# Kernel optimization log

Measured on AMD Instinct MI355X. Metric: run time of the kernel, lower is better.

## Reference

```python
import jax, jax.numpy as jnp
from jax import lax
import numpy as np

D_MODEL = 1024
BATCH = 4
SEQ = 4096
DEPTH = 1
DEC_BATCH = 128
DEC_SEQ = 4
PAST_LEN = 16384

N_HEADS_A = 8
N_KV_A = 2
HD_A = 64
GROUP_A = N_HEADS_A // N_KV_A
WINDOW = 128
BLOCK = WINDOW
ROPE_THETA = 500000.0
ROPE_DIM = HD_A // 4
N_HEADS_R = 4
DK_R = 128
DV_R = 256
RET_CHUNK = 128
RET_THETA = 10000.0
D_FF = 3 * D_MODEL
CONV_W = 3
EPS = 1e-6
NEG_INF = -1e30

Q_A = N_HEADS_A * HD_A
KV_A = N_KV_A * HD_A
QK_R = N_HEADS_R * DK_R
V_R = N_HEADS_R * DV_R
D_IN = Q_A + 2 * KV_A + 2 * QK_R + 2 * V_R + 2 * D_MODEL


def split_points():
    sizes = [Q_A, KV_A, KV_A, QK_R, QK_R, V_R, V_R, D_MODEL, D_MODEL]
    return np.cumsum(sizes)[:-1].tolist()


def rms_norm(x, g):
    xf = x.astype(jnp.float32)
    xf = xf * lax.rsqrt(jnp.mean(xf * xf, axis=-1, keepdims=True) + EPS)
    return (xf * g.astype(jnp.float32)).astype(x.dtype)


def head_rms(x):
    return x * lax.rsqrt(jnp.mean(x * x, axis=-1, keepdims=True) + EPS)


def rope_partial(x, pos):
    half = ROPE_DIM // 2
    inv = 1.0 / (ROPE_THETA ** (jnp.arange(half, dtype=jnp.float32) / half))
    ang = pos.astype(jnp.float32)[:, None] * inv[None, :]
    cos = jnp.cos(ang)[:, None, :]
    sin = jnp.sin(ang)[:, None, :]
    xr = x[..., :ROPE_DIM].astype(jnp.float32)
    x1, x2 = xr[..., :half], xr[..., half:]
    rot = jnp.concatenate([x1 * cos - x2 * sin, x2 * cos + x1 * sin], axis=-1)
    return jnp.concatenate([rot.astype(x.dtype), x[..., ROPE_DIM:]], axis=-1)


def rope_ret(x, pos):
    ang = 1.0 / (RET_THETA ** jnp.linspace(0.0, 1.0, DK_R // 2, dtype=jnp.float32))
    ang = jnp.repeat(ang, 2)
    th = pos.astype(jnp.float32)[:, None] * ang[None, :]
    cos = jnp.cos(th)[:, None, :]
    sin = jnp.sin(th)[:, None, :]
    x1 = x[..., ::2]
    x2 = x[..., 1::2]
    rot = jnp.stack([-x2, x1], axis=-1).reshape(x.shape)
    return x * cos + rot * sin


def window_attn(q, k, v, qpos, kpos, sinks):
    B, Tq = q.shape[0], q.shape[1]
    qg = q.reshape(B, Tq, N_KV_A, GROUP_A, HD_A)
    s = jnp.einsum('bqkgd,bskd->bkgqs', qg, k).astype(jnp.float32) * (HD_A ** -0.5)
    valid = ((kpos[None, :] <= qpos[:, None])
             & (kpos[None, :] > qpos[:, None] - WINDOW)
             & (kpos[None, :] >= 0))
    s = jnp.where(valid, s, NEG_INF)
    sink = jnp.broadcast_to(sinks.astype(jnp.float32).reshape(N_KV_A, GROUP_A, 1, 1),
                            s.shape[:-1] + (1,))
    p = jax.nn.softmax(jnp.concatenate([s, sink], axis=-1), axis=-1)[..., :-1]
    o = jnp.einsum('bkgqs,bskd->bqkgd', p.astype(v.dtype), v)
    return o.reshape(B, Tq, N_HEADS_A * HD_A)


def banded_window_attn(q, k, v, pos, sinks):
    B, T = q.shape[0], q.shape[1]
    nb = T // BLOCK
    qb = q.reshape(B, nb, BLOCK, N_HEADS_A, HD_A)
    kb = k.reshape(B, nb, BLOCK, N_KV_A, HD_A)
    vb = v.reshape(B, nb, BLOCK, N_KV_A, HD_A)
    pad = ((0, 0), (1, 0), (0, 0), (0, 0), (0, 0))
    kband = jnp.concatenate([jnp.pad(kb, pad)[:, :-1], kb], axis=2)
    vband = jnp.concatenate([jnp.pad(vb, pad)[:, :-1], vb], axis=2)
    qpos = pos.reshape(nb, BLOCK)
    kpos = jnp.concatenate([qpos - BLOCK, qpos], axis=-1)
    o = jax.vmap(window_attn, in_axes=(1, 1, 1, 0, 0, None), out_axes=1)(
        qb, kband, vband, qpos, kpos, sinks)
    return o.reshape(B, T, N_HEADS_A * HD_A)


def ret_log_decay():
    return jnp.log1p(-jnp.exp2(-5.0 - jnp.arange(N_HEADS_R, dtype=jnp.float32)))


def retention_chunk(q, k, v, s0, log_g):
    L = q.shape[1]
    idx = jnp.arange(L, dtype=jnp.float32)
    diff = idx[:, None] - idx[None, :]
    dmask = jnp.where(diff >= 0, jnp.exp(log_g[:, None, None] * jnp.maximum(diff, 0.0)), 0.0)
    scores = jnp.einsum('bihd,bjhd->bhij', q, k) * dmask[None]
    inner = jnp.einsum('bhij,bjhe->bihe', scores, v)
    q_decay = jnp.exp(log_g[None, :] * (idx[:, None] + 1.0))
    cross = jnp.einsum('bihd,bhde->bihe', q, s0) * q_decay[None, :, :, None]
    k_decay = jnp.exp(log_g[None, :] * (L - 1.0 - idx[:, None]))
    s_new = (jnp.exp(log_g * L)[None, :, None, None] * s0
             + jnp.einsum('bjhd,bjhe->bhde', k * k_decay[None, :, :, None], v))
    return inner + cross, s_new


def retention(q, k, v, s0):
    B, T = q.shape[0], q.shape[1]
    c = RET_CHUNK if T % RET_CHUNK == 0 else T
    nc = T // c
    log_g = ret_log_decay()

    def to_chunks(a):
        return a.reshape((B, nc, c) + a.shape[2:]).swapaxes(0, 1)

    def step(s, qkv):
        o, s = retention_chunk(qkv[0], qkv[1], qkv[2], s, log_g)
        return s, o

    s_final, o = lax.scan(step, s0, (to_chunks(q), to_chunks(k), to_chunks(v)))
    o = o.swapaxes(0, 1).reshape(B, T, N_HEADS_R, DV_R)
    return o, s_final


def conv_ffn(xn, conv_ctx, w_up, conv_w, conv_b, w_down):
    T = xn.shape[1]
    u = xn @ w_up
    u_ext = jnp.concatenate([conv_ctx.astype(u.dtype), u], axis=1)
    c = conv_b
    for tap in range(CONV_W):
        c = c + u_ext[:, tap:tap + T] * conv_w[tap]
    a, b = jnp.split(c, 2, axis=-1)
    h = jax.nn.gelu(a, approximate=True) * b
    return h @ w_down, u_ext[:, -(CONV_W - 1):]


def trunk_layer(x, pos, ctx_k, ctx_v, ctx_pos, ret_s0, conv_ctx,
                w_in, sinks, w_a_proj, w_r_proj, w_o,
                g_pre_mix, g_post_mix, g_pre_ffn, g_post_ffn,
                w_up, conv_w, conv_b, w_down):
    B, T = x.shape[0], x.shape[1]
    xn = rms_norm(x, g_pre_mix)
    h = xn @ w_in
    q_a, k_a, v_a, q_r, k_r, v_r, gate_r, gm_a, gm_r = jnp.split(h, split_points(), axis=-1)
    q_a = rope_partial(q_a.reshape(B, T, N_HEADS_A, HD_A), pos)
    k_a = rope_partial(k_a.reshape(B, T, N_KV_A, HD_A), pos)
    v_a = v_a.reshape(B, T, N_KV_A, HD_A)
    if ctx_k is None:
        o_a = banded_window_attn(q_a, k_a, v_a, pos, sinks)
        new_k, new_v = k_a[:, -WINDOW:], v_a[:, -WINDOW:]
    else:
        k_all = jnp.concatenate([ctx_k.astype(k_a.dtype), k_a], axis=1)
        v_all = jnp.concatenate([ctx_v.astype(v_a.dtype), v_a], axis=1)
        kpos = jnp.concatenate([ctx_pos, pos])
        o_a = window_attn(q_a, k_all, v_all, pos, kpos, sinks)
        new_k, new_v = k_all[:, -WINDOW:], v_all[:, -WINDOW:]
    qr = rope_ret(q_r.reshape(B, T, N_HEADS_R, DK_R).astype(jnp.float32), pos)
    kr = rope_ret(k_r.reshape(B, T, N_HEADS_R, DK_R).astype(jnp.float32), pos) * (DK_R ** -0.5)
    vr = v_r.reshape(B, T, N_HEADS_R, DV_R).astype(jnp.float32)
    o_r, new_s = retention(qr, kr, vr, ret_s0.astype(jnp.float32))
    o_r = head_rms(o_r).reshape(B, T, V_R).astype(x.dtype)
    y_a = o_a @ w_a_proj
    y_r = (jax.nn.silu(gate_r) * o_r) @ w_r_proj
    mixed = (jax.nn.sigmoid(gm_a) * y_a + jax.nn.sigmoid(gm_r) * y_r) @ w_o
    x = x + rms_norm(mixed, g_post_mix)
    f, new_conv = conv_ffn(rms_norm(x, g_pre_ffn), conv_ctx, w_up, conv_w, conv_b, w_down)
    x = x + rms_norm(f, g_post_ffn)
    return x, new_k, new_v, new_s, new_conv


def setup_inputs(seed: int = 0) -> dict:
    key = jax.random.key(seed)
    ks = jax.random.split(key, 20)
    F2 = 2 * D_FF

    def nrm(k, shape, scale):
        return jax.random.normal(k, shape, jnp.float32) * scale

    return {
        'x_prompt': nrm(ks[0], (BATCH, SEQ, D_MODEL), 1.0),
        'x_sample': nrm(ks[1], (DEC_BATCH, DEC_SEQ, D_MODEL), 1.0),
        'cache_k': nrm(ks[2], (DEPTH, DEC_BATCH, WINDOW, N_KV_A, HD_A), 1.0),
        'cache_v': nrm(ks[3], (DEPTH, DEC_BATCH, WINDOW, N_KV_A, HD_A), 1.0),
        'state_ret': nrm(ks[4], (DEPTH, DEC_BATCH, N_HEADS_R, DK_R, DV_R), 0.3),
        'state_conv': nrm(ks[5], (DEPTH, DEC_BATCH, CONV_W - 1, F2), 1.0),
        'w_in': nrm(ks[6], (DEPTH, D_MODEL, D_IN), D_MODEL ** -0.5),
        'attn_sinks': nrm(ks[7], (DEPTH, N_HEADS_A), 0.5),
        'w_a_proj': nrm(ks[8], (DEPTH, Q_A, D_MODEL), Q_A ** -0.5),
        'w_r_proj': nrm(ks[9], (DEPTH, V_R, D_MODEL), V_R ** -0.5),
        'w_o': nrm(ks[10], (DEPTH, D_MODEL, D_MODEL), D_MODEL ** -0.5),
        'g_pre_mix': 1.0 + nrm(ks[11], (DEPTH, D_MODEL), 0.05),
        'g_post_mix': 1.0 + nrm(ks[12], (DEPTH, D_MODEL), 0.05),
        'g_pre_ffn': 1.0 + nrm(ks[13], (DEPTH, D_MODEL), 0.05),
        'g_post_ffn': 1.0 + nrm(ks[14], (DEPTH, D_MODEL), 0.05),
        'w_up': nrm(ks[15], (DEPTH, D_MODEL, F2), D_MODEL ** -0.5),
        'conv_w': nrm(ks[16], (DEPTH, CONV_W, F2), CONV_W ** -0.5),
        'conv_b': nrm(ks[17], (DEPTH, F2), 0.01),
        'w_down': nrm(ks[18], (DEPTH, D_FF, D_MODEL), D_FF ** -0.5),
    }


def reference(x_prompt, x_sample, cache_k, cache_v, state_ret, state_conv,
              w_in, attn_sinks, w_a_proj, w_r_proj, w_o,
              g_pre_mix, g_post_mix, g_pre_ffn, g_post_ffn,
              w_up, conv_w, conv_b, w_down):
    bp, tp = x_prompt.shape[0], x_prompt.shape[1]
    ts = x_sample.shape[1]
    pos_p = jnp.arange(tp, dtype=jnp.int32)
    pos_s = PAST_LEN + jnp.arange(ts, dtype=jnp.int32)
    ctx_pos = PAST_LEN - WINDOW + jnp.arange(WINDOW, dtype=jnp.int32)
    hp, hs = x_prompt, x_sample
    kp_l, vp_l, sp_l, cp_l = [], [], [], []
    ks_l, vs_l, ss_l, cs_l = [], [], [], []
    for l in range(DEPTH):
        w = (w_in[l], attn_sinks[l], w_a_proj[l], w_r_proj[l], w_o[l],
             g_pre_mix[l], g_post_mix[l], g_pre_ffn[l], g_post_ffn[l],
             w_up[l], conv_w[l], conv_b[l], w_down[l])
        ret0 = jnp.zeros((bp, N_HEADS_R, DK_R, DV_R), jnp.float32)
        conv0 = jnp.zeros((bp, CONV_W - 1, 2 * D_FF), x_prompt.dtype)
        hp, kp, vp, sp, cp = trunk_layer(hp, pos_p, None, None, None, ret0, conv0, *w)
        hs, kss, vss, sss, css = trunk_layer(hs, pos_s, cache_k[l], cache_v[l], ctx_pos,
                                             state_ret[l], state_conv[l], *w)
        kp_l.append(kp); vp_l.append(vp); sp_l.append(sp); cp_l.append(cp)
        ks_l.append(kss); vs_l.append(vss); ss_l.append(sss); cs_l.append(css)
    k_prompt = jnp.stack(kp_l)
    v_prompt = jnp.stack(vp_l)
    ret_prompt = jnp.stack(sp_l)
    conv_prompt = jnp.stack(cp_l)
    k_sample = jnp.stack(ks_l)
    v_sample = jnp.stack(vs_l)
    ret_sample = jnp.stack(ss_l)
    conv_sample = jnp.stack(cs_l)
    return (hp, hs, k_prompt, v_prompt, ret_prompt, conv_prompt,
            k_sample, v_sample, ret_sample, conv_sample)
```

## Files before the change

kernel.hip:

```cpp
#include <hip/hip_runtime.h>
#include <hip/hip_cooperative_groups.h>
#include <cstdio>
#include <cstdint>
#include <cmath>
namespace cg = cooperative_groups;
namespace pg8 {
#define PG8_LAS __attribute__((address_space(3)))
typedef unsigned short bf16_t;
typedef short bf16x8 __attribute__((ext_vector_type(8)));
typedef float f32x4 __attribute__((ext_vector_type(4)));
typedef unsigned u32x4 __attribute__((ext_vector_type(4)));
constexpr int BM = 256, BK = 64, HALF = 128, HTB = HALF * BK * 2  , STAGE_BYTES = 8 * HTB, NXCD = 8, WGM = 8;

__host__ __device__ __forceinline__ int lds_byte(int r, int c) { const int st = (r >> 4) * 2 + (c >> 5), rr = r & 15, cc = c & 31, ob = rr * 64 + cc * 2; return st * 1024 + (ob ^ (((ob >> 9) & 1) << 5)); }
__host__ __device__ __forceinline__ void stage_rc(int b, int& R, int& C) { const int st = b / 1024, sb = b % 1024, swz = sb ^ (((sb >> 9) & 1) << 5); R = (st >> 1) * 16 + swz / 64; C = (st & 1) * 32 + (swz % 64) / 2; }
__host__ __device__ __forceinline__ int perm32(int rho) { const int n = rho >> 4, i = rho & 15; return 8 * (i >> 2) + 4 * n + (i & 3); }

struct Unit { int pm, pn; };
struct Gemm { const bf16_t* A; const bf16_t* Bt; int M, N, K, lda; };

struct StaticOrder {
    int nM, nN, nwg, G, c;
    __host__ __device__ void init(int M, int N, int G_, int c_) { nM = M / BM; nN = N / BM; nwg = nM * nN; G = G_; c = c_; }
    __host__ __device__ bool next(int i, Unit& u) const {
// ... 264 lines not shown
        PG8_WAIT_V(6); PG8_BAR;
    }
    for (;;) {
        const bool has_next = S.next(ui + 1, nxt);
        const char* nA = has_next ? (const char*)g.A + (size_t)nxt.pm * tstepA : cA; const char* nB = has_next ? (const char*)g.Bt + (size_t)nxt.pn * tstepB : cB;
        for (int t = 0; t < nt; t += 2) {
            const bool last = (t == nt - 2);
            const char* a1 = cA + (size_t)(t + 1) * kstep;
            const char* a2 = last ? nA : cA + (size_t)(t + 2) * kstep; const char* b2 = last ? nB : cB + (size_t)(t + 2) * kstep;
            const char* a3 = a2 + kstep; const char* b3 = b2 + kstep;
            if (last && has_next) S.a_ready(nxt);
            if constexpr (SP2) {
            PG8_LDB(B0, 0, 0); PG8_LDB(B1, 0, 1); PG8_SCHED; PG8_LDA(At, 0, 0); PG8_STAGE(PG8_SA(1, 1), a1 + hstepA, voffA);
            PG8_WAIT_V(8); PG8_WAIT_L(0); PG8_BAR; PG8_MMA(0, 0, At, B0); PG8_MMA(0, 1, At, B1); PG8_BAR; PG8_SCHED;
            PG8_LDA(At, 0, 1); PG8_STAGE(PG8_SB(0, 0), b2, voffB); PG8_STAGE(PG8_SB(0, 1), b2 + hstepB, voffB); PG8_STAGE(PG8_SA(0, 0), a2, voffA);
            PG8_WAIT_V(8); PG8_WAIT_L(0); PG8_BAR; PG8_MMA(1, 0, At, B0); PG8_MMA(1, 1, At, B1); PG8_BAR; PG8_SCHED;
            PG8_LDB(B0, 1, 0); PG8_LDB(B1, 1, 1); PG8_SCHED; PG8_LDA(At, 1, 0); PG8_STAGE(PG8_SA(0, 1), a2 + hstepA, voffA);
            PG8_WAIT_V(8); PG8_WAIT_L(0); PG8_BAR; PG8_MMA(0, 0, At, B0); PG8_MMA(0, 1, At, B1); PG8_BAR; PG8_SCHED;
            PG8_LDA(At, 1, 1); PG8_STAGE(PG8_SB(1, 0), b3, voffB); PG8_STAGE(PG8_SB(1, 1), b3 + hstepB, voffB); PG8_STAGE(PG8_SA(1, 0), a3, voffA);
            PG8_WAIT_V(8); PG8_WAIT_L(0); PG8_BAR; PG8_MMA(1, 0, At, B0); PG8_MMA(1, 1, At, B1); PG8_BAR; PG8_SCHED;
            } else {
            PG8_LDB(B0, 0, 0); PG8_SCHED; PG8_LDA(At, 0, 0); PG8_STAGE(PG8_SA(1, 1), a1 + hstepA, voffA);
            PG8_WAIT_L(8); PG8_BAR; PG8_WAIT_L(0); PG8_MMA(0, 0, At, B0); PG8_BAR; PG8_SCHED;
            PG8_LDB(B1, 0, 1); PG8_STAGE(PG8_SB(0, 0), b2, voffB);
            PG8_BAR; PG8_WAIT_L(0); PG8_MMA(0, 1, At, B1); PG8_BAR;
            PG8_LDA(At, 0, 1); PG8_STAGE(PG8_SA(0, 0), a2, voffA);
            PG8_BAR; PG8_WAIT_L(0); PG8_MMA(1, 0, At, B0); PG8_BAR; PG8_SCHED;
            PG8_STAGE(PG8_SB(0, 1), b2 + hstepB, voffB);
            PG8_WAIT_V(6); PG8_BAR; PG8_MMA(1, 1, At, B1); PG8_BAR;
            PG8_LDB(B0, 1, 0); PG8_SCHED; PG8_LDA(At, 1, 0); PG8_STAGE(PG8_SA(0, 1), a2 + hstepA, voffA);
            PG8_WAIT_L(8); PG8_BAR; PG8_WAIT_L(0); PG8_MMA(0, 0, At, B0); PG8_BAR; PG8_SCHED;
            PG8_LDB(B1, 1, 1); PG8_STAGE(PG8_SB(1, 0), b3, voffB);
            PG8_BAR; PG8_WAIT_L(0); PG8_MMA(0, 1, At, B1); PG8_BAR;
            PG8_LDA(At, 1, 1); PG8_STAGE(PG8_SA(1, 0), a3, voffA);
            PG8_BAR; PG8_WAIT_L(0); PG8_MMA(1, 0, At, B0); PG8_BAR; PG8_SCHED;
            PG8_STAGE(PG8_SB(1, 1), b3 + hstepB, voffB);
            PG8_WAIT_V(6); PG8_BAR; PG8_MMA(1, 1, At, B1); PG8_BAR;
            }
        }
        if constexpr (ALIGN_EPI) { if (wr == 0) PG8_BAR; }
        if constexpr (!Epi::AFTER_DRAIN) { E(acc, cur, wr, wc, fr, fq); S.done(cur); }
        if (!has_next) break;
#pragma unroll
        for (int a = 0; a < 2; ++a)
#pragma unroll
            for (int b = 0; b < 2; ++b)
#pragma unroll
                for (int m = 0; m < 4; ++m)
#pragma unroll
                    for (int n = 0; n < 2; ++n) acc[a][b][m][n] = (f32x4){0.f, 0.f, 0.f, 0.f};
        cur = nxt; cA = nA; cB = nB; ++ui;
        if constexpr (ALIGN_EPI) { if (wr == 1) PG8_BAR; }
    }
    PG8_WAIT_V(0);
    if constexpr (!ALIGN_EPI) { if (wr == 0) PG8_BAR; }
    PG8_BAR;
    if constexpr (Epi::AFTER_DRAIN) { E.fused(acc, cur, wr, wc, fr, fq, lds, wid, lane); S.done(cur); }
#undef PG8_SA
#undef PG8_SB
#undef PG8_STAGE
#undef PG8_LDA
#undef PG8_LDB
#undef PG8_MMA
#undef PG8_WAIT_V
#undef PG8_WAIT_L
#undef PG8_BAR
#undef PG8_SCHED
}
}

#define LAS __attribute__((address_space(3)))
using pg8::bf16_t; using pg8::bf16x8; using pg8::f32x4; using pg8::u32x4;
typedef float f32x2 __attribute__((ext_vector_type(2)));
typedef unsigned u32x2 __attribute__((ext_vector_type(2)));
typedef short v4i16 __attribute__((ext_vector_type(4)));

constexpr int MP = 16384, MS = 512, M = MP + MS, D = 1024, DIN = 5888, F2 = 6144, DFF = 3072, TSEQ = 4096;
constexpr int C_QA = 0, C_KA = 512, C_VA = 640, C_QR = 768, C_KR = 1280, C_VR = 1792, C_GATE = 2816, C_GMA = 3840, C_GMR = 4864;
constexpr float EPS = 1e-6f;
constexpr int NTHREADS = 512, NWAVES = 8;
constexpr int LDS_BYTES = 147456;

constexpr size_t MiB = 1u << 20;
constexpr size_t WS_TABA = 0, WS_TABR = 512 * 1024;
constexpr size_t WS_WIN = 3 * MiB;
constexpr size_t WS_WUP = WS_WIN + (size_t)DIN * D * 2;
constexpr size_t WS_WDN = WS_WUP + (size_t)F2 * D * 2;
constexpr size_t WS_XN = WS_WDN + (size_t)D * DFF * 2;
constexpr size_t WS_R1 = WS_XN + (size_t)M * D * 2;
constexpr size_t R1_G = 0, R1_F = (size_t)M * DFF * 2, R1_UH = R1_F + (size_t)M * D * 2, R1_US = R1_UH + (size_t)264 * 4 * F2 * 2, R1_X1 = R1_US + (size_t)MS * F2 * 2, R1_END = R1_X1 + (size_t)M * D * 2;
static_assert(R1_END <= (size_t)M * DIN * 2, "R1 overlay");
static_assert(WS_R1 + (size_t)M * DIN * 2 <= 256 * MiB, "ws map");
constexpr size_t O_Y = 0, O_KP = (size_t)M * D, O_VP = O_KP + 65536, O_RP = O_VP + 65536, O_CP = O_RP + 524288, O_KS = O_CP + 49152, O_VS = O_KS + 2097152, O_RS = O_VS + 2097152, O_CS = O_RS + 16777216, O_END = O_CS + 1572864;

struct Args {
    const float *x_prompt, *x_sample, *cache_k, *cache_v, *state_ret, *state_conv, *w_in, *sinks, *w_a, *w_r, *w_o, *g_pre_mix, *g_post_mix, *g_pre_ffn, *g_post_ffn, *w_up, *conv_w, *conv_b, *w_down;
    float* out; unsigned char* ws; int ph_lo, ph_hi;
};

__device__ __forceinline__ float bf2f(bf16_t h) { return __uint_as_float((unsigned)h << 16); }
__device__ __forceinline__ float bflo(unsigned w) { return __uint_as_float(w << 16); }
__device__ __forceinline__ float bfhi(unsigned w) { return __uint_as_float(w & 0xffff0000u); }
__device__ __forceinline__ unsigned pk2(float lo, float hi) { return pg8::cvt_pk_bf16(lo, hi); }
__device__ __forceinline__ float wave_sum(float v) {
#pragma unroll
    for (int o = 1; o < 64; o <<= 1) v += __shfl_xor(v, o);
    return v;
}
__device__ __forceinline__ float wave_max(float v) {
#pragma unroll
    for (int o = 1; o < 64; o <<= 1) v = fmaxf(v, __shfl_xor(v, o));
    return v;
}
__device__ __forceinline__ float ret_log2g(int h) { return log2f(1.0f - exp2f(-5.0f - (float)h)); }
__device__ __forceinline__ bf16x8 tr_pair(const LAS unsigned char* p0, const LAS unsigned char* p1) {
    const v4i16 a = __builtin_amdgcn_ds_read_tr16_b64_v4i16((LAS v4i16*)p0), b = __builtin_amdgcn_ds_read_tr16_b64_v4i16((LAS v4i16*)p1);
    return (bf16x8){a[0], a[1], a[2], a[3], b[0], b[1], b[2], b[3]};
}
__device__ __forceinline__ bf16x8 cat8(u32x2 a, u32x2 b) { const u32x4 w = {a.x, a.y, b.x, b.y}; return __builtin_bit_cast(bf16x8, w); }

__device__ __forceinline__ void p0_transpose_item(const float* W, int K, int N, bf16_t* WT, int k0, int n0, int drow0, LAS float* scr, int lane) {
    f32x4 wv[8];
#pragma unroll
    for (int i = 0; i < 8; ++i) wv[i] = *(const f32x4*)(W + (size_t)(k0 + 8 * i + (lane >> 3)) * N + n0 + 4 * (lane & 7));
#pragma unroll
    for (int i = 0; i < 8; ++i) { LAS float* d = scr + (8 * i + (lane >> 3)) * 33 + 4 * (lane & 7); d[0] = wv[i].x; d[1] = wv[i].y; d[2] = wv[i].z; d[3] = wv[i].w; }
    asm volatile("s_waitcnt lgkmcnt(0)" ::: "memory");
    const int c = lane & 7;
#pragma unroll
    for (int j = 0; j < 4; ++j) { const int n = (lane >> 3) + 8 * j; const LAS float* s = scr + (8 * c) * 33 + n;
        u32x4 o; o.x = pk2(s[0 * 33], s[1 * 33]); o.y = pk2(s[2 * 33], s[3 * 33]); o.z = pk2(s[4 * 33], s[5 * 33]); o.w = pk2(s[6 * 33], s[7 * 33]);
        *(u32x4*)(WT + (size_t)(drow0 + n) * K + k0 + 8 * c) = o; }
    asm volatile("s_waitcnt lgkmcnt(0)" ::: "memory");
}
__device__ __forceinline__ void rms_row_to_bf16(const float* xrow, const float* g, bf16_t* orow, int lane) {
    f32x4 v[4]; float s = 0.f;
#pragma unroll
    for (int j = 0; j < 4; ++j) { v[j] = *((const f32x4*)xrow + lane + 64 * j); s += (v[j].x * v[j].x + v[j].y * v[j].y) + (v[j].z * v[j].z + v[j].w * v[j].w); }
    const float rstd = rsqrtf(wave_sum(s) * (1.f / D) + EPS);
#pragma unroll
    for (int j = 0; j < 4; ++j) { const f32x4 gg = *((const f32x4*)g + lane + 64 * j);
        u32x2 w; w.x = pk2(v[j].x * rstd * gg.x, v[j].y * rstd * gg.y); w.y = pk2(v[j].z * rstd * gg.z, v[j].w * rstd * gg.w);
        *((u32x2*)orow + lane + 64 * j) = w; }
}
__device__ __forceinline__ void p0_prologue(const Args& a, LAS unsigned char* lds, int tid, int lane, int wave) {
    unsigned char* ws = a.ws;
    LAS float* scr = (LAS float*)(lds + wave * 16384);
    const int gw = blockIdx.x * NWAVES + wave, NGW = gridDim.x * NWAVES;
    bf16_t* WinT = (bf16_t*)(ws + WS_WIN); bf16_t* WupT = (bf16_t*)(ws + WS_WUP); bf16_t* WdnT = (bf16_t*)(ws + WS_WDN);
    bf16_t* WoT = (bf16_t*)(a.out + O_CS); bf16_t* WaT = WoT + 1024 * 1024; bf16_t* WrT = WaT + 1024 * 512;
    constexpr int I_IN = 16 * (DIN / 32), I_A = 8 * 32, I_R = 16 * 32, I_O = 16 * 32, I_UP = 16 * (F2 / 32), I_DN = 48 * 32;
    constexpr int NITEMS = I_IN + I_A + I_R + I_O + I_UP + I_DN;
    for (int it = gw; it < NITEMS; it += NGW) {
        int r = it;
        if (r < I_IN) { const int nb = r % (DIN / 32), kb = r / (DIN / 32); p0_transpose_item(a.w_in, D, DIN, WinT, 64 * kb, 32 * nb, 32 * nb, scr, lane); continue; } r -= I_IN;
        if (r < I_A) { const int nb = r % 32, kb = r / 32; p0_transpose_item(a.w_a, 512, D, WaT, 64 * kb, 32 * nb, 32 * nb, scr, lane); continue; } r -= I_A;
        if (r < I_R) { const int nb = r % 32, kb = r / 32; p0_transpose_item(a.w_r, D, D, WrT, 64 * kb, 32 * nb, 32 * nb, scr, lane); continue; } r -= I_R;
        if (r < I_O) { const int nb = r % 32, kb = r / 32; p0_transpose_item(a.w_o, D, D, WoT, 64 * kb, 32 * nb, 32 * nb, scr, lane); continue; } r -= I_O;
        if (r < I_UP) { const int nb = r % (F2 / 32), kb = r / (F2 / 32); const int n0 = 32 * nb;
            const int drow = n0 < DFF ? (n0 / 128) * 256 + (n0 % 128) : ((n0 - DFF) / 128) * 256 + 128 + ((n0 - DFF) % 128);
            p0_transpose_item(a.w_up, D, F2, WupT, 64 * kb, n0, drow, scr, lane); continue; } r -= I_UP;
        { const int nb = r % 32, kb = r / 32; p0_transpose_item(a.w_down, DFF, D, WdnT, 64 * kb, 32 * nb, 32 * nb, scr, lane); }
    }
    bf16_t* XN = (bf16_t*)(ws + WS_XN);
    for (int m = gw; m < M; m += NGW) { const float* xr = m < MP ? a.x_prompt + (size_t)m * D : a.x_sample + (size_t)(m - MP) * D; rms_row_to_bf16(xr, a.g_pre_mix, XN + (size_t)m * D, lane); }
    f32x2* tabA = (f32x2*)(ws + WS_TABA); f32x2* tabR = (f32x2*)(ws + WS_TABR);
// ... 243 lines not shown
        for (int ks = 0; ks < 4; ++ks) { const int d0 = 32 * ks + 4 * fq + tq, d1 = d0 + 16;
#pragma unroll
            for (int blk = 0; blk < 16; ++blk) { const int colb = (32 * (blk >> 1) + 8 * tpp + 4 * (blk & 1)) * 2; const bf16x8 sf = tr_pair(BIG + d0 * 544 + colb, BIG + d1 * 544 + colb);
                acc[blk] = __builtin_amdgcn_mfma_f32_16x16x32_bf16(sf, qf[ks], acc[blk], 0, 0, 0); } }
        const float qd = exp2f(l2g * (float)(qi + 1));
#pragma unroll
        for (int blk = 0; blk < 16; ++blk) acc[blk] = acc[blk] * qd;
    }
    bf16x8 pf[4];
#pragma unroll
    for (int G = 0; G < 4; ++G) {
        f32x4 sc[2];
#pragma unroll
        for (int e = 0; e < 2; ++e) { const int jb = 2 * G + e; sc[e] = (f32x4){0.f, 0.f, 0.f, 0.f};
            if (jb <= wave) {
#pragma unroll
                for (int ks = 0; ks < 4; ++ks) { const LAS unsigned char* kp = Kimg + (16 * jb + fr) * 288 + (32 * ks + 4 * fq) * 2;
                    const bf16x8 kf = cat8(*(const LAS u32x2*)kp, *(const LAS u32x2*)(kp + 32)); sc[e] = __builtin_amdgcn_mfma_f32_16x16x32_bf16(kf, qf[ks], sc[e], 0, 0, 0); }
#pragma unroll
                for (int r = 0; r < 4; ++r) { const int j = 16 * jb + 4 * fq + r; sc[e][r] = (j <= qi) ? sc[e][r] * exp2f(l2g * (float)(qi - j)) : 0.f; }
            } }
        const u32x4 pw = {pk2(sc[0][0], sc[0][1]), pk2(sc[0][2], sc[0][3]), pk2(sc[1][0], sc[1][1]), pk2(sc[1][2], sc[1][3])};
        pf[G] = __builtin_bit_cast(bf16x8, pw);
    }
    __syncthreads();
#pragma unroll
    for (int i = 0; i < 8; ++i) { const int id = tid + NTHREADS * i, j = id >> 5, ch = id & 31; *(LAS u32x4*)(BIG + j * 544 + ch * 16) = vreg[i]; }
#pragma unroll
    for (int k = 0; k < 8; ++k) greg[k] = *(const u32x4*)(H + qrow * DIN + C_GATE + h * 256 + 32 * k + 8 * fq);
    __syncthreads();
#pragma unroll
    for (int G = 0; G < 4; ++G) {
        if (2 * G <= wave) { const int j0 = 32 * G + 4 * fq + tq, j1 = j0 + 16;
#pragma unroll
            for (int blk = 0; blk < 16; ++blk) { const int colb = (32 * (blk >> 1) + 8 * tpp + 4 * (blk & 1)) * 2; const bf16x8 vf = tr_pair(BIG + j0 * 544 + colb, BIG + j1 * 544 + colb);
                acc[blk] = __builtin_amdgcn_mfma_f32_16x16x32_bf16(vf, pf[G], acc[blk], 0, 0, 0); } }
    }
    float ss = 0.f;
#pragma unroll
    for (int blk = 0; blk < 16; ++blk) ss += (acc[blk][0] * acc[blk][0] + acc[blk][1] * acc[blk][1]) + (acc[blk][2] * acc[blk][2] + acc[blk][3] * acc[blk][3]);
    ss += __shfl_xor(ss, 16); ss += __shfl_xor(ss, 32);
    const float rstd = rsqrtf(ss * (1.f / 256.f) + EPS);
#pragma unroll
    for (int k = 0; k < 8; ++k) {
        const u32x4 gw = greg[k]; u32x4 w;
#pragma unroll
        for (int q = 0; q < 4; ++q) { const float g0 = bflo(gw[q]), g1 = bfhi(gw[q]); const f32x4 av = acc[2 * k + (q >> 1)];
            const float a0 = av[(2 * q) & 3], a1 = av[(2 * q + 1) & 3];
            w[q] = pk2(a0 * rstd * g0 / (1.f + __expf(-g0)), a1 * rstd * g1 / (1.f + __expf(-g1))); }
        *(u32x4*)(H + qrow * DIN + C_VR + h * 256 + 32 * k + 8 * fq) = w;
    }
    __syncthreads();
}

__device__ __forceinline__ f32x4 tail_gemm(const bf16_t* A, int lda, const bf16_t* Bt, int K, LAS unsigned char* lds, int tid, int lane, int wave, f32x4 acc) {
    const int fr = lane & 15, fq = lane >> 4, nc = K / 512;
    LAS unsigned char* Ai = lds; LAS unsigned char* Bi = lds + 33280;
    u32x4 ra[4], rb[8];
#pragma unroll
    for (int i = 0; i < 4; ++i) { const int id = tid + NTHREADS * i; ra[i] = *(const u32x4*)(A + (size_t)(id >> 6) * lda + (id & 63) * 8); }
#pragma unroll
    for (int i = 0; i < 8; ++i) { const int id = tid + NTHREADS * i; rb[i] = *(const u32x4*)(Bt + (size_t)(id >> 6) * K + (id & 63) * 8); }
#pragma nounroll
    for (int c = 0; c < nc; ++c) {
#pragma unroll
        for (int i = 0; i < 4; ++i) { const int id = tid + NTHREADS * i; *(LAS u32x4*)(Ai + (id >> 6) * 1040 + (id & 63) * 16) = ra[i]; }
#pragma unroll
        for (int i = 0; i < 8; ++i) { const int id = tid + NTHREADS * i; *(LAS u32x4*)(Bi + (id >> 6) * 1040 + (id & 63) * 16) = rb[i]; }
        __syncthreads();
        if (c + 1 < nc) {
#pragma unroll
            for (int i = 0; i < 4; ++i) { const int id = tid + NTHREADS * i; ra[i] = *(const u32x4*)(A + (size_t)(id >> 6) * lda + (c + 1) * 512 + (id & 63) * 8); }
#pragma unroll
            for (int i = 0; i < 8; ++i) { const int id = tid + NTHREADS * i; rb[i] = *(const u32x4*)(Bt + (size_t)(id >> 6) * K + (c + 1) * 512 + (id & 63) * 8); }
        }
        const LAS unsigned char* ap = Ai + (16 * (wave >> 2) + fr) * 1040 + fq * 16; const LAS unsigned char* bp = Bi + (16 * (wave & 3) + fr) * 1040 + fq * 16;
#pragma unroll
        for (int ks = 0; ks < 16; ++ks) { const bf16x8 av = *(const LAS bf16x8*)(ap + ks * 64), bv = *(const LAS bf16x8*)(bp + ks * 64); acc = __builtin_amdgcn_mfma_f32_16x16x32_bf16(bv, av, acc, 0, 0, 0); }
        __syncthreads();
    }
    return acc;
}

__global__ void __launch_bounds__(NTHREADS, 2) fwd_megakernel(Args a) {
    extern __shared__ __attribute__((aligned(16))) unsigned char lds_raw[];
    LAS unsigned char* lds = (LAS unsigned char*)lds_raw;
    cg::grid_group grid = cg::this_grid();
    const int tid = threadIdx.x, lane = tid & 63, wave = __builtin_amdgcn_readfirstlane(tid >> 6);
    const int nblk = gridDim.x, blk = blockIdx.x;
    unsigned char* ws = a.ws;
    bf16_t* WinT = (bf16_t*)(ws + WS_WIN); bf16_t* WupT = (bf16_t*)(ws + WS_WUP); bf16_t* WdnT = (bf16_t*)(ws + WS_WDN);
    bf16_t* WoT = (bf16_t*)(a.out + O_CS); bf16_t* WaT = WoT + 1024 * 1024; bf16_t* WrT = WaT + 1024 * 512;
    bf16_t* XN = (bf16_t*)(ws + WS_XN); bf16_t* H = (bf16_t*)(ws + WS_R1);
    bf16_t* MIXb = (bf16_t*)(ws + WS_R1);
    bf16_t* G = (bf16_t*)(ws + WS_R1 + R1_G); bf16_t* Fb = (bf16_t*)(ws + WS_R1 + R1_F); bf16_t* X1b = (bf16_t*)(ws + WS_R1 + R1_X1); bf16_t* UH = (bf16_t*)(ws + WS_R1 + R1_UH); bf16_t* US = (bf16_t*)(ws + WS_R1 + R1_US);
    bf16_t* ST = (bf16_t*)(a.out + O_Y);
    float* Y = a.out + O_Y;
    const int lo = a.ph_lo, hi = a.ph_hi;
#ifndef PROBE_REP_MASK
#define PROBE_REP_MASK 0
#endif
#define IN(k) (lo <= (k) && (k) < hi)
#define REPS(k) (((PROBE_REP_MASK >> (k)) & 1) ? 2 : 1)
#define SEAM(k) do { if (IN(k) && IN((k) + 1)) { asm volatile("s_waitcnt vmcnt(0)" ::: "memory"); __syncthreads(); grid.sync(); } } while (0)

    if (IN(0)) { p0_prologue(a, lds, tid, lane, wave); }
    SEAM(0);
    if (IN(1)) {
        pg8::Gemm g{XN, WinT, M, DIN, D, D}; pg8::StaticOrder S; S.init(M, DIN, nblk, blk);
        pg8::EpiH E{H, (const pg8::f32x2e*)(ws + WS_TABA), (const pg8::f32x2e*)(ws + WS_TABR)};
        pg8::gemm_phase<pg8::EpiH, pg8::StaticOrder, true, true>(lds, g, S, E);
    }
    SEAM(1);
    if (IN(2)) {
        for (int u = blk; u < 1024; u += nblk) { const int head = u & 7, qb = (u >> 3) & 31, b = u >> 8; attn_prompt_unit(H, a.sinks, lds, b, qb, head, tid, lane, wave); }
        for (int u = blk; u < 512; u += nblk) { const int h = u & 3, c = (u >> 2) & 31, b = u >> 7; ret_u_unit(H, ST, lds, b, c, h, tid, lane, wave); }
        for (int u = blk; u < 128; u += nblk) { attn_sample_unit(a, H, lds, u, tid, lane, wave); __syncthreads(); }
        for (int u = blk; u < 512; u += nblk) { ret_sample_unit(a, H, lds, u >> 2, u & 3, tid, lane, wave); }
        for (int e = blk * NTHREADS + tid; e < 4 * 128 * 128; e += nblk * NTHREADS) { const int gd = e & 127, r = (e >> 7) & 127, b = e >> 14; const size_t row = (size_t)b * TSEQ + TSEQ - 128 + r;
            a.out[O_KP + e] = bf2f(H[row * DIN + C_KA + gd]); a.out[O_VP + e] = bf2f(H[row * DIN + C_VA + gd]); }
    }
    SEAM(2);
    if (IN(3)) {
        for (int e4 = blk * NTHREADS + tid; e4 < 16 * 8192; e4 += nblk * NTHREADS) {
            const int bh = e4 >> 13, idx = (e4 & 8191) * 4, b = bh >> 2, h = bh & 3;
            const float gL = exp2f(128.f * ret_log2g(h));
            f32x4 S = {0.f, 0.f, 0.f, 0.f};
#pragma unroll 8
            for (int c = 0; c < 32; ++c) { bf16_t* p = ST + ((size_t)(b * 32 + c) * 4 + h) * 32768 + idx; const u32x2 uw = *(const u32x2*)p; u32x2 sw; sw.x = pk2(S.x, S.y); sw.y = pk2(S.z, S.w); *(u32x2*)p = sw;
                const f32x4 uu = {bflo(uw.x), bfhi(uw.x), bflo(uw.y), bfhi(uw.y)}; S = S * gL + uu; }
            *(f32x4*)(a.out + O_RP + (size_t)bh * 32768 + idx) = S;
        }
    }
    SEAM(3);
    if (IN(4)) {
        for (int u = blk; u < 512; u += nblk) { const int h = u & 3, c = (u >> 2) & 31, b = u >> 7; ret_out_unit(H, ST, lds, b, c, h, tid, lane, wave); }
    }
    SEAM(4);
    if (IN(5)) {
        { pg8::Gemm g{H + C_QA, WaT, MP, D, 512, DIN}; pg8::StaticOrder S; S.init(MP, D, nblk, blk);
          pg8::EpiGate<false> E{XN, H + C_GMA, DIN}; pg8::gemm_phase<pg8::EpiGate<false>, pg8::StaticOrder, true, true>(lds, g, S, E); }
        __syncthreads();
        { pg8::Gemm g{H + C_VR, WrT, MP, D, D, DIN}; pg8::StaticOrder S; S.init(MP, D, nblk, blk);
          pg8::EpiGate<true> E{XN, H + C_GMR, DIN}; pg8::gemm_phase<pg8::EpiGate<true>, pg8::StaticOrder, true, true>(lds, g, S, E); }
        for (int piece = blk; piece < 256; piece += nblk) {
            const int fr = lane & 15, fq = lane >> 4; const size_t prow = (size_t)MP + 32 * (piece >> 4); const size_t row = prow + 16 * (wave >> 2) + fr; const int pcol = 64 * (piece & 15), col0 = pcol + 16 * (wave & 3);
            const f32x4 aa = tail_gemm(H + prow * DIN + C_QA, DIN, WaT + (size_t)pcol * 512, 512, lds, tid, lane, wave, (f32x4){0.f, 0.f, 0.f, 0.f});
            const f32x4 ar = tail_gemm(H + prow * DIN + C_VR, DIN, WrT + (size_t)pcol * 1024, 1024, lds, tid, lane, wave, (f32x4){0.f, 0.f, 0.f, 0.f});
            const int cb = col0 + 4 * fq;
            const u32x2 ga = *(const u32x2*)(H + row * DIN + C_GMA + cb), gr = *(const u32x2*)(H + row * DIN + C_GMR + cb);
            u32x2 w; w.x = pk2(pg8::sigmoidf_(bflo(ga.x)) * aa[0] + pg8::sigmoidf_(bflo(gr.x)) * ar[0], pg8::sigmoidf_(bfhi(ga.x)) * aa[1] + pg8::sigmoidf_(bfhi(gr.x)) * ar[1]);
            w.y = pk2(pg8::sigmoidf_(bflo(ga.y)) * aa[2] + pg8::sigmoidf_(bflo(gr.y)) * ar[2], pg8::sigmoidf_(bfhi(ga.y)) * aa[3] + pg8::sigmoidf_(bfhi(gr.y)) * ar[3]);
            *(u32x2*)(XN + row * D + cb) = w;
        }
    }
    SEAM(5);
    if (IN(6)) {
        pg8::Gemm g{XN, WoT, MP, D, D, D}; pg8::StaticOrder S; S.init(MP, D, nblk, blk);
        pg8::EpiBf16<0> E{MIXb, D, nullptr, 0, 0, 1.f}; pg8::gemm_phase<pg8::EpiBf16<0>, pg8::StaticOrder, true, true>(lds, g, S, E);
        for (int piece = blk; piece < 256; piece += nblk) {
            const int fr = lane & 15, fq = lane >> 4; const size_t prow = (size_t)MP + 32 * (piece >> 4); const size_t row = prow + 16 * (wave >> 2) + fr; const int pcol = 64 * (piece & 15), col0 = pcol + 16 * (wave & 3);
            const f32x4 ac = tail_gemm(XN + prow * D, D, WoT + (size_t)pcol * 1024, 1024, lds, tid, lane, wave, (f32x4){0.f, 0.f, 0.f, 0.f});
            u32x2 w; w.x = pk2(ac[0], ac[1]); w.y = pk2(ac[2], ac[3]); *(u32x2*)(MIXb + row * D + col0 + 4 * fq) = w;
        }
    }
    SEAM(6);
    if (IN(7)) {
        f32x4 gpm[2][2], gpf[2][2];
#pragma unroll
        for (int j = 0; j < 2; ++j)
#pragma unroll
            for (int e = 0; e < 2; ++e) { gpm[j][e] = *((const f32x4*)a.g_post_mix + 2 * (lane + 64 * j) + e); gpf[j][e] = *((const f32x4*)a.g_pre_ffn + 2 * (lane + 64 * j) + e); }
        for (int p = blk * NWAVES + wave; p < M / 2; p += nblk * NWAVES) {
            u32x4 mb[2][2]; f32x4 xx[2][2][2];
#pragma unroll
            for (int rr = 0; rr < 2; ++rr) { const int m = 2 * p + rr; const float* xr = m < MP ? a.x_prompt + (size_t)m * D : a.x_sample + (size_t)(m - MP) * D;
#pragma unroll
                for (int j = 0; j < 2; ++j) { mb[rr][j] = *((const u32x4*)(MIXb + (size_t)m * D) + lane + 64 * j); xx[rr][j][0] = *((const f32x4*)xr + 2 * (lane + 64 * j)); xx[rr][j][1] = *((const f32x4*)xr + 2 * (lane + 64 * j) + 1); } }
            float mv[2][2][8]; float ss[2];
#pragma unroll
            for (int rr = 0; rr < 2; ++rr) { ss[rr] = 0.f;
#pragma unroll
                for (int j = 0; j < 2; ++j)
#pragma unroll
                    for (int q = 0; q < 4; ++q) { const unsigned w = mb[rr][j][q]; mv[rr][j][2 * q] = bflo(w); mv[rr][j][2 * q + 1] = bfhi(w); ss[rr] += mv[rr][j][2 * q] * mv[rr][j][2 * q] + mv[rr][j][2 * q + 1] * mv[rr][j][2 * q + 1]; } }
            ss[0] = wave_sum(ss[0]); ss[1] = wave_sum(ss[1]);
            float s2[2];
// ... 46 lines not shown
#pragma unroll
            for (int tap = 0; tap < 3; ++tap) { LD8F(wa[tap], a.conv_w + (size_t)tap * F2 + ch); LD8F(wb[tap], a.conv_w + (size_t)tap * F2 + DFF + ch); }
            LD8F(ba, a.conv_b + ch); LD8F(bb, a.conv_b + DFF + ch);
            float gg[8];
#pragma unroll
            for (int i = 0; i < 8; ++i) { const float ca = ba[i] + wa[0][i] * ua[0][i] + wa[1][i] * ua[1][i] + wa[2][i] * ua[2][i], cb = bb[i] + wb[0][i] * ub[0][i] + wb[1][i] * ub[1][i] + wb[2][i] * ub[2][i];
                gg[i] = pg8::gelu_tanh(ca) * cb; }
            u32x4 w; w.x = pk2(gg[0], gg[1]); w.y = pk2(gg[2], gg[3]); w.z = pk2(gg[4], gg[5]); w.w = pk2(gg[6], gg[7]);
            *(u32x4*)(G + (size_t)row * DFF + ch) = w;
        }
    }
    SEAM(9);
    if (IN(10)) {
        pg8::Gemm g{G, WdnT, MP, D, DFF, DFF}; pg8::StaticOrder S; S.init(MP, D, nblk, blk);
        pg8::EpiBf16<0> E{Fb, D, nullptr, 0, 0, 1.f}; pg8::gemm_phase<pg8::EpiBf16<0>, pg8::StaticOrder, true, true>(lds, g, S, E);
        for (int piece = blk; piece < 256; piece += nblk) {
            const int fr = lane & 15, fq = lane >> 4; const size_t prow = (size_t)MP + 32 * (piece >> 4); const size_t row = prow + 16 * (wave >> 2) + fr; const int pcol = 64 * (piece & 15), col0 = pcol + 16 * (wave & 3);
            const f32x4 ac = tail_gemm(G + prow * DFF, DFF, WdnT + (size_t)pcol * DFF, DFF, lds, tid, lane, wave, (f32x4){0.f, 0.f, 0.f, 0.f});
            u32x2 w; w.x = pk2(ac[0], ac[1]); w.y = pk2(ac[2], ac[3]); *(u32x2*)(Fb + row * D + col0 + 4 * fq) = w;
        }
    }
    SEAM(10);
    if (IN(11)) {
        f32x4 gpo[2][2];
#pragma unroll
        for (int j = 0; j < 2; ++j)
#pragma unroll
            for (int e = 0; e < 2; ++e) gpo[j][e] = *((const f32x4*)a.g_post_ffn + 2 * (lane + 64 * j) + e);
        for (int p = blk * NWAVES + wave; p < M / 2; p += nblk * NWAVES) {
            u32x4 fb[2][2], xb[2][2];
#pragma unroll
            for (int rr = 0; rr < 2; ++rr) { const int m = 2 * p + rr;
#pragma unroll
                for (int j = 0; j < 2; ++j) { fb[rr][j] = *((const u32x4*)(Fb + (size_t)m * D) + lane + 64 * j); xb[rr][j] = *((const u32x4*)(X1b + (size_t)m * D) + lane + 64 * j); } }
            float ss[2];
#pragma unroll
            for (int rr = 0; rr < 2; ++rr) { ss[rr] = 0.f;
#pragma unroll
                for (int j = 0; j < 2; ++j)
#pragma unroll
                    for (int q = 0; q < 4; ++q) { const unsigned w = fb[rr][j][q]; ss[rr] += bflo(w) * bflo(w) + bfhi(w) * bfhi(w); } }
            ss[0] = wave_sum(ss[0]); ss[1] = wave_sum(ss[1]);
#pragma unroll
            for (int rr = 0; rr < 2; ++rr) { const int m = 2 * p + rr; const float rstd = rsqrtf(ss[rr] * (1.f / D) + EPS);
#pragma unroll
                for (int j = 0; j < 2; ++j)
#pragma unroll
                    for (int e = 0; e < 2; ++e) { f32x4 y;
#pragma unroll
                        for (int q = 0; q < 2; ++q) { const unsigned fw = fb[rr][j][2 * e + q], xw = xb[rr][j][2 * e + q];
                            y[2 * q] = bflo(xw) + bflo(fw) * rstd * gpo[j][e][2 * q]; y[2 * q + 1] = bfhi(xw) + bfhi(fw) * rstd * gpo[j][e][2 * q + 1]; }
                        *((f32x4*)(Y + (size_t)m * D) + 2 * (lane + 64 * j) + e) = y; } }
        }
    }
#undef IN
#undef SEAM
}

#ifndef MK_SPLIT
#define MK_SPLIT 0
#endif
extern "C" void kernel_launch(void* const* d_in, const int* in_sizes, int n_in, void* d_out, int out_size, void* d_ws, size_t ws_size, hipStream_t stream) {
    static int grid = 0;
    if (grid == 0) {
        int dev = 0, cus = 0, per_cu = 0;
        if (hipGetDevice(&dev) != hipSuccess || hipDeviceGetAttribute(&cus, hipDeviceAttributeMultiprocessorCount, dev) != hipSuccess) { fprintf(stderr, "kernel_launch: device query failed\n"); grid = -1; return; }
        if (hipFuncSetAttribute((const void*)fwd_megakernel, hipFuncAttributeMaxDynamicSharedMemorySize, LDS_BYTES) != hipSuccess) { fprintf(stderr, "kernel_launch: hipFuncSetAttribute failed\n"); grid = -1; return; }
        if (hipOccupancyMaxActiveBlocksPerMultiprocessor(&per_cu, (const void*)fwd_megakernel, NTHREADS, LDS_BYTES) != hipSuccess || per_cu < 1) { fprintf(stderr, "kernel_launch: occupancy query says %d\n", per_cu); per_cu = 1; }
        (void)hipGetLastError();
        grid = cus * 1;
        if (ws_size < 256 * MiB || out_size != (int)O_END || n_in != 19) fprintf(stderr, "kernel_launch: unexpected sizes ws %zu out %d n_in %d\n", ws_size, out_size, n_in);
    }
    if (grid < 0) return;
    Args a{};
    a.x_prompt = (const float*)d_in[0]; a.x_sample = (const float*)d_in[1]; a.cache_k = (const float*)d_in[2]; a.cache_v = (const float*)d_in[3]; a.state_ret = (const float*)d_in[4];
    a.state_conv = (const float*)d_in[5]; a.w_in = (const float*)d_in[6]; a.sinks = (const float*)d_in[7]; a.w_a = (const float*)d_in[8]; a.w_r = (const float*)d_in[9]; a.w_o = (const float*)d_in[10];
    a.g_pre_mix = (const float*)d_in[11]; a.g_post_mix = (const float*)d_in[12]; a.g_pre_ffn = (const float*)d_in[13]; a.g_post_ffn = (const float*)d_in[14];
    a.w_up = (const float*)d_in[15]; a.conv_w = (const float*)d_in[16]; a.conv_b = (const float*)d_in[17]; a.w_down = (const float*)d_in[18];
    a.out = (float*)d_out; a.ws = (unsigned char*)d_ws;
#if MK_SPLIT
    for (int ph = 0; ph < 12; ++ph) { a.ph_lo = ph; a.ph_hi = ph + 1; hipLaunchKernelGGL(fwd_megakernel, dim3(grid), dim3(NTHREADS), LDS_BYTES, stream, a); }
#else
    a.ph_lo = 0; a.ph_hi = 12;
    void* args[] = {&a};
    const hipError_t e = hipLaunchCooperativeKernel((const void*)fwd_megakernel, dim3(grid), dim3(NTHREADS), args, LDS_BYTES, stream);
    if (e != hipSuccess) fprintf(stderr, "kernel_launch: cooperative launch failed: %s (grid %d)\n", hipGetErrorString(e), grid);
#endif
}
```

Before: 1.174 ms.

## Replace cooperative grid.sync with hierarchical per-XCD atomic barrier

Adds a two-level grid barrier: blocks arrive on a per-XCD counter, the last arriver on each XCD joins a top-level counter, then releases its XCD through a generation word. Every phase seam after the first uses it instead of cg grid.sync. The goal is to cut cross-die atomic traffic and barrier latency across the megakernel's many phase boundaries. It needs a memset of the barrier words before each launch and adds a timeout fallback, which risks subtle memory-ordering or hang problems.

```diff
diff --git a/kernel.hip b/kernel.hip
--- a/kernel.hip
+++ b/kernel.hip
@@ -370,6 +370,7 @@
 constexpr int LDS_BYTES = 147456;
 
 constexpr size_t MiB = 1u << 20;
+constexpr size_t WS_BAR = 41 * 65536;
 constexpr size_t WS_TABA = 0, WS_TABR = 512 * 1024;
 constexpr size_t WS_WIN = 3 * MiB;
 constexpr size_t WS_WUP = WS_WIN + (size_t)DIN * D * 2;
@@ -779,6 +780,75 @@
     return acc;
 }
 
+#define XB_TMO      128
+#define XB_XCNT(j)  (256  + 64 * (j))
+#define XB_XSUB(j)  (1280 + 64 * (j))
+#define XB_XGEN(j)  (2304 + 64 * (j))
+#define XB_TOP      3328
+#define XB_TOPGEN   3392
+#define XCD_BAR_WORDS 3456
+#define XB_SPIN_CAP (1u << 18)
+
+__device__ __forceinline__ unsigned xb_ld(unsigned* p)              { return __hip_atomic_load(p, __ATOMIC_RELAXED, __HIP_MEMORY_SCOPE_AGENT); }
+__device__ __forceinline__ unsigned xb_add(unsigned* p, unsigned v) { return __hip_atomic_fetch_add(p, v, __ATOMIC_RELAXED, __HIP_MEMORY_SCOPE_AGENT); }
+__device__ __forceinline__ unsigned xb_xcc_id() { return (unsigned)__builtin_amdgcn_s_getreg((3 << 11) | 20) & 0xFu; }
+#define XB_SPIN(cond, bar) do { unsigned _sp = 0; while (cond) { __builtin_amdgcn_s_sleep(1); \
+    if ((++_sp & 255u) == 0u) { if (xb_ld(&(bar)[XB_TMO])) break; if (_sp > XB_SPIN_CAP) { atomicAdd(&(bar)[XB_TMO], 1u); break; } } } } while (0)
+
+struct XcdBarrier {
+    unsigned* bar; unsigned x;
+    volatile LAS unsigned* st;
+};
+
+__device__ __forceinline__ XcdBarrier xcd_barrier_post(unsigned* bar, volatile LAS unsigned* st) {
+    XcdBarrier b; b.bar = bar; b.x = xb_xcc_id(); b.st = st;
+    if (threadIdx.x == 0) (void)xb_add(&bar[XB_XCNT(b.x)], 1u);
+    return b;
+}
+__device__ __forceinline__ void xcd_barrier_complete(unsigned* bar, unsigned x, unsigned& nloc, unsigned& nx) {
+    const unsigned G = gridDim.x * gridDim.y * gridDim.z;
+    unsigned sum, cnt, mine, sp = 0u;
+    for (;;) {
+        sum = 0u; cnt = 0u; mine = 0u;
+#pragma unroll
+        for (unsigned j = 0; j < 16; ++j) { const unsigned c = xb_ld(&bar[XB_XCNT(j)]); sum += c; cnt += (c > 0u) ? 1u : 0u; mine = (j == x) ? c : mine; }
+        if (sum == G) break;
+        __builtin_amdgcn_s_sleep(1);
+        if ((++sp & 255u) == 0u) { if (xb_ld(&bar[XB_TMO])) break; if (sp > XB_SPIN_CAP) { atomicAdd(&bar[XB_TMO], 1u); break; } }
+    }
+    nloc = mine > 0u ? mine : 1u; nx = cnt > 0u ? cnt : 1u;
+}
+
+__device__ __forceinline__ void xcd_barrier(const XcdBarrier& b) {
+    asm volatile("s_waitcnt vmcnt(0)" ::: "memory");
+    __syncthreads();
+    if (threadIdx.x == 0) {
+        unsigned* bar = b.bar;
+        __builtin_amdgcn_s_waitcnt(0);
+        unsigned nloc = b.st[0], nx = b.st[1];
+        if (nloc == 0u) { xcd_barrier_complete(bar, b.x, nloc, nx); b.st[0] = nloc; b.st[1] = nx; }
+        const unsigned old = xb_add(&bar[XB_XSUB(b.x)], 1u);
+        const unsigned gen = old / nloc;
+        if (old + 1u == (gen + 1u) * nloc) {
+            __builtin_amdgcn_fence(__ATOMIC_RELEASE, "agent");
+            asm volatile("s_waitcnt vmcnt(0)" ::: "memory");
+            const unsigned og = xb_add(&bar[XB_TOP], 1u);
+            const unsigned tg = og / nx;
+            if (og + 1u == (tg + 1u) * nx) xb_add(&bar[XB_TOPGEN], 1u);
+            else XB_SPIN(xb_ld(&bar[XB_TOPGEN]) == tg, bar);
+            __builtin_amdgcn_fence(__ATOMIC_ACQUIRE, "agent");
+            xb_add(&bar[XB_XGEN(b.x)], 1u);
+            asm volatile("s_waitcnt vmcnt(0)" ::: "memory");
+        } else {
+            XB_SPIN(xb_ld(&bar[XB_XGEN(b.x)]) == gen, bar);
+            __builtin_amdgcn_fence(__ATOMIC_ACQUIRE, "agent");
+            asm volatile("s_waitcnt vmcnt(0)" ::: "memory");
+        }
+    }
+    __syncthreads();
+}
+
+
 __global__ void __launch_bounds__(NTHREADS, 2) fwd_megakernel(Args a) {
     extern __shared__ __attribute__((aligned(16))) unsigned char lds_raw[];
     LAS unsigned char* lds = (LAS unsigned char*)lds_raw;
@@ -794,12 +864,17 @@
     bf16_t* ST = (bf16_t*)(a.out + O_Y);
     float* Y = a.out + O_Y;
     const int lo = a.ph_lo, hi = a.ph_hi;
+    volatile LAS unsigned* xst = (volatile LAS unsigned*)(lds + 131072 + 64);
+    if (tid == 0) { xst[0] = 0u; xst[1] = 0u; }
+    __syncthreads();
+    XcdBarrier xbar; xbar.bar = (unsigned*)(ws + WS_BAR); xbar.x = 0; xbar.st = nullptr;
+    if (hi - lo > 1) xbar = xcd_barrier_post((unsigned*)(ws + WS_BAR), xst);
 #ifndef PROBE_REP_MASK
 #define PROBE_REP_MASK 0
 #endif
 #define IN(k) (lo <= (k) && (k) < hi)
 #define REPS(k) (((PROBE_REP_MASK >> (k)) & 1) ? 2 : 1)
-#define SEAM(k) do { if (IN(k) && IN((k) + 1)) { asm volatile("s_waitcnt vmcnt(0)" ::: "memory"); __syncthreads(); grid.sync(); } } while (0)
+#define SEAM(k) do { if (IN(k) && IN((k) + 1)) { if ((k) == 0) { asm volatile("s_waitcnt vmcnt(0)" ::: "memory"); __syncthreads(); grid.sync(); } else xcd_barrier(xbar); } } while (0)
 
     if (IN(0)) { p0_prologue(a, lds, tid, lane, wave); }
     SEAM(0);
@@ -1012,6 +1087,7 @@
     for (int ph = 0; ph < 12; ++ph) { a.ph_lo = ph; a.ph_hi = ph + 1; hipLaunchKernelGGL(fwd_megakernel, dim3(grid), dim3(NTHREADS), LDS_BYTES, stream, a); }
 #else
     a.ph_lo = 0; a.ph_hi = 12;
+    if (hipMemsetAsync((unsigned char*)d_ws + WS_BAR, 0, 16384, stream) != hipSuccess) { fprintf(stderr, "kernel_launch: memset of the barrier words failed\n"); return; }
     void* args[] = {&a};
     const hipError_t e = hipLaunchCooperativeKernel((const void*)fwd_megakernel, dim3(grid), dim3(NTHREADS), args, LDS_BYTES, stream);
     if (e != hipSuccess) fprintf(stderr, "kernel_launch: cooperative launch failed: %s (grid %d)\n", hipGetErrorString(e), grid);
```

Measured after the change: 974.4 us. -17.0%, faster.
